# Kernel tuning notes

Measured on AMD Instinct MI355X. Metric: run time of the kernel, lower is better.

Reference implementation:

```python
import math
import numpy as np
import jax, jax.numpy as jnp
from jax import lax

D_MODEL = 1024
BATCH = 16
SEQ = 256
DEPTH = 2
DEC_BATCH = 2
DEC_SEQ = 1024
PAST_LEN = 512

GRID_W = 64
Q_BLOCK = 128
EPS = 1e-6
ROPE_BASE = 10000.0

MLA_HEADS = 8
MLA_Q_RANK = 256
MLA_KV_RANK = 128
MLA_NOPE = 64
MLA_ROPE = 32
MLA_V = 64
MLA_QK = MLA_NOPE + MLA_ROPE
RET_HEADS = 4
RET_DK = 64
RET_DV = 128
RET_CHUNK = 64
DIFF_HEADS = 4
DIFF_DH = 64
DIFF_W = DIFF_HEADS * 2 * DIFF_DH
RWKV_HEADS = 8
RWKV_HS = 64
RWKV_W = RWKV_HEADS * RWKV_HS
RWKV_W_LORA = 64
RWKV_A_LORA = 64
RWKV_G_LORA = 128
D_FF = 2816

EVEN_SIZES = (MLA_Q_RANK, MLA_KV_RANK, MLA_ROPE, RET_HEADS * RET_DK, RET_HEADS * RET_DK, RET_HEADS * RET_DV, RET_HEADS * RET_DV)
EVEN_IN = sum(EVEN_SIZES)
RWKV_SIZES = (RWKV_W, RWKV_W, RWKV_W, RWKV_W_LORA, RWKV_W_LORA, RWKV_A_LORA, RWKV_A_LORA, RWKV_G_LORA)
RWKV_IN = sum(RWKV_SIZES)
ODD_SIZES = (DIFF_W, DIFF_W, DIFF_W, RWKV_IN)
ODD_IN = sum(ODD_SIZES)


def rms_norm(x, g):
    xf = x.astype(jnp.float32)
    y = xf * lax.rsqrt(jnp.mean(jnp.square(xf), axis=-1, keepdims=True) + EPS)
    return (y * g.astype(jnp.float32)).astype(x.dtype)


def split_cols(x, sizes):
    idx = np.cumsum(sizes)[:-1].tolist()
    return jnp.split(x, idx, axis=-1)


def modulation(cond, ada_w, ada_b):
    m = (jax.nn.silu(cond) @ ada_w + ada_b)[:, None, :]
    return jnp.split(m, 6, axis=-1)


def axial_rope(row, col, rot_dim):
    n_freq = rot_dim // 4
    inv = ROPE_BASE ** (-jnp.arange(n_freq, dtype=jnp.float32) / n_freq)
    ang = jnp.concatenate([row.astype(jnp.float32)[:, None] * inv, col.astype(jnp.float32)[:, None] * inv], -1)
    return jnp.cos(ang), jnp.sin(ang)


def apply_rope(x, cos, sin):
    shape = (x.shape[1],) + (1,) * (x.ndim - 3) + (cos.shape[-1],)
    cos, sin = cos.reshape(shape), sin.reshape(shape)
    xf = x.astype(jnp.float32)
    x1, x2 = xf[..., 0::2], xf[..., 1::2]
    out = jnp.stack([x1 * cos - x2 * sin, x1 * sin + x2 * cos], -1).reshape(x.shape)
    return out.astype(x.dtype)


def rope_tail(x, cos, sin):
    r = 2 * cos.shape[-1]
    return jnp.concatenate([x[..., :-r], apply_rope(x[..., -r:], cos, sin)], -1)


def centred_neighbours(x):
    xp = jnp.pad(x, ((0, 0), (1, 1), (0, 0)))
    return 0.5 * (xp[:, :-2] + xp[:, 2:])


def dwconv3(x, w, b):
    xp = jnp.pad(x, ((0, 0), (1, 1), (0, 0)))
    return xp[:, :-2] * w[0] + x * w[1] + xp[:, 2:] * w[2] + b


def attend_blocks(q, k, v):
    b, nq, h, dq = q.shape
    nb = nq // Q_BLOCK
    scale = dq ** -0.5
    qb = jnp.moveaxis(q.reshape(b, nb, Q_BLOCK, h, dq), 1, 0)

    def one_block(qi):
        s = jnp.einsum('bqhd,bkhd->bhqk', qi, k).astype(jnp.float32) * scale
        p = jax.nn.softmax(s, axis=-1).astype(v.dtype)
        return jnp.einsum('bhqk,bkhe->bqhe', p, v)

    o = lax.map(one_block, qb)
    return jnp.moveaxis(o, 0, 1).reshape(b, nq, h, v.shape[-1])


def diff_attend_blocks(q, k, v, lam):
    b, nq, h, _, d = q.shape
    nb = nq // Q_BLOCK
    scale = d ** -0.5
    qb = jnp.moveaxis(q.reshape(b, nb, Q_BLOCK, h, 2, d), 1, 0)

    def one_block(qi):
        s = jnp.einsum('bqhcd,bkhcd->bchqk', qi, k).astype(jnp.float32) * scale
        p = jax.nn.softmax(s, axis=-1)
        w = (p[:, 0] - lam * p[:, 1]).astype(v.dtype)
        return jnp.einsum('bhqk,bkhe->bqhe', w, v)

    o = lax.map(one_block, qb)
    return jnp.moveaxis(o, 0, 1).reshape(b, nq, h, v.shape[-1])


def retention_chunks(q, k, v, log_g, s0):
    b, n, h, _ = q.shape
    dv = v.shape[-1]
    nc = n // RET_CHUNK

    def chunks(t):
        return jnp.moveaxis(t.astype(jnp.float32).reshape(b, nc, RET_CHUNK, h, t.shape[-1]), 1, 0)

    pos = jnp.arange(RET_CHUNK, dtype=jnp.float32)
    diff = pos[:, None] - pos[None, :]
    intra = jnp.where(diff >= 0, jnp.exp(log_g[:, None, None] * jnp.maximum(diff, 0.0)), 0.0)
    q_dec = jnp.exp(log_g[None, :] * (pos[:, None] + 1.0))
    k_dec = jnp.exp(log_g[None, :] * (RET_CHUNK - 1.0 - pos[:, None]))
    c_dec = jnp.exp(log_g * RET_CHUNK)

    def step(state, inp):
        qc, kc, vc = inp
        scores = jnp.einsum('bihd,bjhd->bhij', qc, kc) * intra
        o = jnp.einsum('bhij,bjhe->bihe', scores, vc) + jnp.einsum('bihd,bhde->bihe', qc * q_dec[:, :, None], state)
        state = state * c_dec[:, None, None] + jnp.einsum('bjhd,bjhe->bhde', kc * k_dec[:, :, None], vc)
        return state, o

    state, o = lax.scan(step, s0.astype(jnp.float32), (chunks(q), chunks(k), chunks(v)))
    return jnp.moveaxis(o, 0, 1).reshape(b, n, h, dv), state


def retention_bidir(q, k, v, decay_logit, s0f, s0b):
    log_g = -jax.nn.softplus(-decay_logit.astype(jnp.float32))
    o_f, s_f = retention_chunks(q, k, v, log_g[0], s0f)
    o_b, s_b = retention_chunks(q[:, ::-1], k[:, ::-1], v[:, ::-1], log_g[1], s0b)
    return o_f + o_b[:, ::-1], s_f, s_b


def rwkv7_scan(r, decay, k, v, kk, a, s0):
    def step(state, inp):
        r_t, w_t, k_t, v_t, kk_t, a_t = inp
        sa = jnp.einsum('bhvk,bhk->bhv', state, kk_t)
        state = (state * w_t[:, :, None, :] - sa[..., None] * (kk_t * a_t)[:, :, None, :]
                 + v_t[..., None] * k_t[:, :, None, :])
        return state, jnp.einsum('bhvk,bhk->bhv', state, r_t)

    xs = tuple(jnp.moveaxis(t, 1, 0) for t in (r, decay, k, v, kk, a))
    state, y = lax.scan(step, s0.astype(jnp.float32), xs)
    return jnp.moveaxis(y, 0, 1), state


def rwkv_inputs(p, mu, w0, w_up, a0, a_up, g_up, k_k, k_a):
    b, n, _ = p.shape
    p = p + (centred_neighbours(p) - p) * mu
    r, k, v, wdf, wdb, adf, adb, gd = split_cols(p, RWKV_SIZES)
    hs = (b, n, RWKV_HEADS, RWKV_HS)
    r, k, v = (t.astype(jnp.float32).reshape(hs) for t in (r, k, v))
    kk = k * k_k.reshape(RWKV_HEADS, RWKV_HS)
    kk = kk * lax.rsqrt(jnp.sum(kk * kk, axis=-1, keepdims=True) + EPS)
    g = jax.nn.sigmoid(gd) @ g_up
    dirs = []
    for d, (wd, ad) in enumerate(((wdf, adf), (wdb, adb))):
        pre = (w0[d] + jnp.tanh(wd) @ w_up[d]).astype(jnp.float32)
        decay = jnp.exp(-jnp.exp(-jax.nn.softplus(-pre) - 0.5)).reshape(hs)
        a = jax.nn.sigmoid((a0[d] + ad @ a_up[d]).astype(jnp.float32)).reshape(hs)
        k_d = k * (1.0 + (a - 1.0) * k_a.reshape(RWKV_HEADS, RWKV_HS))
        dirs.append((decay, a, k_d))
    return r, v, kk, g, dirs


def rwkv_mix(rw, s0f, s0b, r_k, gn):
    r, v, kk, g, dirs = rw
    (w_f, a_f, k_f), (w_b, a_b, k_b) = dirs
    b, n = r.shape[:2]
    y_f, s_f = rwkv7_scan(r, w_f, k_f, v, kk, a_f, s0f)
    y_b, s_b = rwkv7_scan(r[:, ::-1], w_b[:, ::-1], k_b[:, ::-1], v[:, ::-1], kk[:, ::-1], a_b[:, ::-1], s0b)
    y = rms_norm(y_f + y_b[:, ::-1], gn.reshape(RWKV_HEADS, RWKV_HS))
    bonus = (jnp.sum(r * k_f * r_k, -1, keepdims=True) + jnp.sum(r * k_b * r_k, -1, keepdims=True)) * v
    return (y + bonus).reshape(b, n, RWKV_W) * g, s_f, s_b


def mla_keys_values(ckv, krope, w_ukv, kn):
    b, n, _ = ckv.shape
    kv = (ckv @ w_ukv).reshape(b, n, MLA_HEADS, MLA_NOPE + MLA_V)
    k_nope, v = kv[..., :MLA_NOPE], kv[..., MLA_NOPE:]
    k_rope = jnp.broadcast_to(krope[:, :, None, :], (b, n, MLA_HEADS, MLA_ROPE))
    return rms_norm(jnp.concatenate([k_nope, k_rope], -1), kn), v


def even_inputs(h, pe):
    w_in, q_norm, kv_norm, w_uq, w_ukv, qn, kn = pe[:7]
    b, n, _ = h.shape
    cq, ckv, krope, rq, rk, rv, rg = split_cols(h @ w_in, EVEN_SIZES)
    q = rms_norm((rms_norm(cq, q_norm) @ w_uq).reshape(b, n, MLA_HEADS, MLA_QK), qn)
    ckv = rms_norm(ckv, kv_norm)
    k, v = mla_keys_values(ckv, krope, w_ukv, kn)
    rq = rq.reshape(b, n, RET_HEADS, RET_DK)
    rk = rk.reshape(b, n, RET_HEADS, RET_DK) * (RET_DK ** -0.5)
    rv = rv.reshape(b, n, RET_HEADS, RET_DV)
    return q, k, v, ckv, krope, rq, rk, rv, rg


def even_output(mla_o, ret_o, rg, ret_gn, dtype):
    b, n = mla_o.shape[:2]
    ret = jax.nn.silu(rg) * rms_norm(ret_o, ret_gn.reshape(RET_HEADS, RET_DV)).reshape(b, n, -1)
    return jnp.concatenate([mla_o.reshape(b, n, -1).astype(dtype), ret.astype(dtype)], -1)


def even_context(h, pe):
    q, k, v, ckv, krope, rq, rk, rv, rg = even_inputs(h, pe)
    mla_o = attend_blocks(q, k, v)
    s0 = jnp.zeros((h.shape[0], RET_HEADS, RET_DK, RET_DV), jnp.float32)
    ret_o, s_f, s_b = retention_bidir(rq, rk, rv, pe[7], s0, s0)
    out = even_output(mla_o, ret_o, rg, pe[8], h.dtype)
    return out, ckv, krope, jnp.stack([s_f, s_b], 1).astype(h.dtype)


def even_latent(h, ckv_c, krope_c, st, pe, cos, sin):
    q, k, v, _, _, rq, rk, rv, rg = even_inputs(h, pe)
    q, k = rope_tail(q, cos, sin), rope_tail(k, cos, sin)
    k_c, v_c = mla_keys_values(ckv_c, krope_c, pe[4], pe[6])
    mla_o = attend_blocks(q, jnp.concatenate([k, k_c], 1), jnp.concatenate([v, v_c], 1))
    ret_o, _, _ = retention_bidir(rq, rk, rv, pe[7], st[:, 0], st[:, 1])
    return even_output(mla_o, ret_o, rg, pe[8], h.dtype)


def odd_inputs(h, po):
    w_in, qn, kn = po[:3]
    b, n, _ = h.shape
    dq, dk, dv, p = split_cols(h @ w_in, ODD_SIZES)
    q = rms_norm(dq.reshape(b, n, DIFF_HEADS, 2, DIFF_DH), qn)
    k = rms_norm(dk.reshape(b, n, DIFF_HEADS, 2, DIFF_DH), kn)
    v = dv.reshape(b, n, DIFF_HEADS, 2 * DIFF_DH)
    rw = rwkv_inputs(p, *po[5:13])
# ... rest of the reference not shown
```

## Files before the change

kernel.hip:

```cpp
#include <hip/hip_runtime.h>
#include <cstdio>
#include <cstdint>

#define LAS __attribute__((address_space(3)))
typedef unsigned short bf16_t;
typedef short bf16x8 __attribute__((ext_vector_type(8)));
typedef short bf16x4 __attribute__((ext_vector_type(4)));
typedef float f32x4 __attribute__((ext_vector_type(4)));
typedef float f32x2 __attribute__((ext_vector_type(2)));
typedef unsigned u32x2 __attribute__((ext_vector_type(2)));
typedef unsigned u32x4 __attribute__((ext_vector_type(4)));

#define REP_MASK 0u
#define ATT_REP 0
#define SCAN_REP 0
#ifndef CHUNKED_SCAN
#define CHUNKED_SCAN 1
#endif
#ifndef ONE_LAUNCH
#define ONE_LAUNCH 1
#endif

constexpr int NTHREADS = 512;
constexpr int LDS_BYTES = 144 * 1024;
// ... 265 lines not shown
            for (int n = 0; n < 2; ++n) E(pm * 128 + wr * 64 + m * 16 + fr, pn * 128 + wc * 32 + n * 16 + 4 * fq, acc[m][n]);
    }
#undef GS_STAGE
}

constexpr int HTB = 128 * 64 * 2;
struct BigDesc { const bf16_t* A; const bf16_t* Bt; int lda, ldb, nM, nN, nKS, Ksp; };
struct BUnit { int pm, pn, ks; };
__device__ __forceinline__ bool big_next(const BigDesc& g, int i, int G, int c, BUnit& u) {
    const int nNp = g.nN * g.nKS, nwg = g.nM * nNp;
    const long L = (long)i * G + c; if (L >= nwg) return false;
    int wgid = (int)L; { const int q = nwg / 8, r = nwg % 8, xcd = wgid % 8, off = wgid / 8; wgid = (xcd < r ? xcd * (q + 1) : r * (q + 1) + (xcd - r) * q) + off; }
    const int nig = 8 * nNp, gid = wgid / nig, fm = gid * 8, gsz = (g.nM - fm) < 8 ? (g.nM - fm) : 8;
    u.pm = fm + ((wgid % nig) % gsz); const int pnp = (wgid % nig) / gsz; u.pn = pnp / g.nKS; u.ks = pnp % g.nKS; return true;
}
__device__ __forceinline__ int perm32(int rho) { const int n = rho >> 4, i = rho & 15; return 8 * (i >> 2) + 4 * n + (i & 3); }
template <bool PERM, class Epi>
__device__ __forceinline__ void gemm_big(const Frame& F, const BigDesc g, const Epi& E) {
    LAS unsigned char* lds = F.lds;
    const int tid = F.tid, wid = F.wave, lane = F.lane, wr = wid >> 2, wc = wid & 3, fr = lane & 15, fq = lane >> 4;
    const int nt = g.Ksp / 64;
    unsigned voffA[2], voffB[2];
#pragma unroll
    for (int i = 0; i < 2; ++i) { int R, C; stage_rc(tid * 16 + i * 8192, R, C); const int Rb = PERM ? ((R & ~31) + perm32(R & 31)) : R; voffA[i] = (unsigned)(R * g.lda + C) * 2u; voffB[i] = (unsigned)(Rb * g.ldb + C) * 2u; }
    const size_t kstep = (size_t)(64 * 2);
    const size_t hstepA = (size_t)128 * g.lda * 2, hstepB = (size_t)128 * g.ldb * 2;
    const unsigned ldsw = (unsigned)wid * 1024u;
    const int aoff = lds_byte(wr * 64 + fr, fq * 8), boff = lds_byte(wc * 32 + fr, fq * 8);
#define PG8_SA(b, h) (((b) * 2 + (h)) * HTB)
#define PG8_SB(b, h) ((4 + (b) * 2 + (h)) * HTB)
#define PG8_STAGE(bufoff, gbase, voff) do { _Pragma("unroll") for (int _i = 0; _i < 2; ++_i) \
        __builtin_amdgcn_global_load_lds((const unsigned*)((const char*)(gbase) + (voff)[_i]), (LAS unsigned*)(lds + (bufoff) + ldsw + _i * 8192), 16, 0, 0); } while (0)
#define PG8_LDA(dst, b, h) do { _Pragma("unroll") for (int m = 0; m < 4; ++m) _Pragma("unroll") for (int k = 0; k < 2; ++k) dst[m][k] = *(const LAS bf16x8*)(lds + PG8_SA(b, h) + aoff + m * 2048 + k * 1024); } while (0)
#define PG8_LDB(dst, b, h) do { _Pragma("unroll") for (int n = 0; n < 2; ++n) _Pragma("unroll") for (int k = 0; k < 2; ++k) dst[n][k] = *(const LAS bf16x8*)(lds + PG8_SB(b, h) + boff + n * 2048 + k * 1024); } while (0)
#define PG8_MMA(ai, bj, At, Bt) do { __builtin_amdgcn_s_setprio(1); _Pragma("unroll") for (int m = 0; m < 4; ++m) _Pragma("unroll") for (int n = 0; n < 2; ++n) _Pragma("unroll") for (int k = 0; k < 2; ++k) \
        acc[ai][bj][m][n] = __builtin_amdgcn_mfma_f32_16x16x32_bf16(Bt[n][k], At[m][k], acc[ai][bj][m][n], 0, 0, 0); __builtin_amdgcn_s_setprio(0); } while (0)
#define PG8_WAIT_V(n) asm volatile("s_waitcnt vmcnt(" #n ")" ::: "memory")
#define PG8_WAIT_L(n) asm volatile("s_waitcnt lgkmcnt(" #n ")" ::: "memory")
#define PG8_BAR __builtin_amdgcn_s_barrier()
#define PG8_SCHED __builtin_amdgcn_sched_barrier(0)
#define PG8_UA(u) ((const char*)g.A + (size_t)(u).pm * 2 * hstepA + (size_t)(u).ks * g.Ksp * 2)
#define PG8_UB(u) ((const char*)g.Bt + (size_t)(u).pn * 2 * hstepB + (size_t)(u).ks * g.Ksp * 2)
    BUnit cur, nxt; int ui = 0;
    if (!big_next(g, 0, F.G, F.bid, cur)) return;
    f32x4 acc[2][2][4][2];
#pragma unroll
    for (int a = 0; a < 2; ++a)
#pragma unroll
        for (int b = 0; b < 2; ++b)
#pragma unroll
            for (int m = 0; m < 4; ++m)
#pragma unroll
                for (int n = 0; n < 2; ++n) acc[a][b][m][n] = (f32x4){0.f, 0.f, 0.f, 0.f};
    bf16x8 At[4][2], B0[2][2], B1[2][2];
    const char* cA = PG8_UA(cur); const char* cB = PG8_UB(cur);
    PG8_STAGE(PG8_SB(0, 0), cB, voffB); PG8_STAGE(PG8_SB(0, 1), cB + hstepB, voffB); PG8_STAGE(PG8_SA(0, 0), cA, voffA); PG8_STAGE(PG8_SA(0, 1), cA + hstepA, voffA);
    if (wr == 1) PG8_BAR;
    PG8_WAIT_V(2); PG8_BAR;
    PG8_STAGE(PG8_SB(1, 0), cB + kstep, voffB); PG8_STAGE(PG8_SA(1, 0), cA + kstep, voffA); PG8_STAGE(PG8_SB(1, 1), cB + hstepB + kstep, voffB);
    PG8_WAIT_V(6); PG8_BAR;
    for (;;) {
        const bool has_next = big_next(g, ui + 1, F.G, F.bid, nxt);
        const char* nA = has_next ? PG8_UA(nxt) : cA; const char* nB = has_next ? PG8_UB(nxt) : cB;
        for (int t = 0; t < nt; t += 2) {
            const bool last = (t == nt - 2);
            const char* a1 = cA + (size_t)(t + 1) * kstep;
            const char* a2 = last ? nA : cA + (size_t)(t + 2) * kstep; const char* b2 = last ? nB : cB + (size_t)(t + 2) * kstep;
            const char* a3 = a2 + kstep; const char* b3 = b2 + kstep;
            PG8_LDB(B0, 0, 0); PG8_LDB(B1, 0, 1); PG8_SCHED; PG8_LDA(At, 0, 0); PG8_STAGE(PG8_SA(1, 1), a1 + hstepA, voffA);
            PG8_WAIT_V(8); PG8_WAIT_L(0); PG8_BAR; PG8_MMA(0, 0, At, B0); PG8_MMA(0, 1, At, B1); PG8_BAR; PG8_SCHED;
            PG8_LDA(At, 0, 1); PG8_STAGE(PG8_SB(0, 0), b2, voffB); PG8_STAGE(PG8_SB(0, 1), b2 + hstepB, voffB); PG8_STAGE(PG8_SA(0, 0), a2, voffA);
            PG8_WAIT_V(8); PG8_WAIT_L(0); PG8_BAR; PG8_MMA(1, 0, At, B0); PG8_MMA(1, 1, At, B1); PG8_BAR; PG8_SCHED;
            PG8_LDB(B0, 1, 0); PG8_LDB(B1, 1, 1); PG8_SCHED; PG8_LDA(At, 1, 0); PG8_STAGE(PG8_SA(0, 1), a2 + hstepA, voffA);
            PG8_WAIT_V(8); PG8_WAIT_L(0); PG8_BAR; PG8_MMA(0, 0, At, B0); PG8_MMA(0, 1, At, B1); PG8_BAR; PG8_SCHED;
            PG8_LDA(At, 1, 1); PG8_STAGE(PG8_SB(1, 0), b3, voffB); PG8_STAGE(PG8_SB(1, 1), b3 + hstepB, voffB); PG8_STAGE(PG8_SA(1, 0), a3, voffA);
            PG8_WAIT_V(8); PG8_WAIT_L(0); PG8_BAR; PG8_MMA(1, 0, At, B0); PG8_MMA(1, 1, At, B1); PG8_BAR; PG8_SCHED;
        }
        if (wr == 0) PG8_BAR;
        {
            const int row0 = cur.pm * 256 + wr * 64 + fr, col0 = cur.pn * 256 + wc * 32 + (PERM ? 8 : 4) * fq;
#pragma unroll
            for (int ai = 0; ai < 2; ++ai)
#pragma unroll
                for (int m = 0; m < 4; ++m)
#pragma unroll
                    for (int bj = 0; bj < 2; ++bj) {
                        if constexpr (PERM) E.e8(row0 + ai * 128 + m * 16, col0 + bj * 128, acc[ai][bj][m][0], acc[ai][bj][m][1], cur.ks);
                        else {
#pragma unroll
                            for (int n = 0; n < 2; ++n) E(row0 + ai * 128 + m * 16, col0 + bj * 128 + n * 16, acc[ai][bj][m][n], cur.ks);
                        }
                    }
        }
        if (!has_next) break;
#pragma unroll
        for (int a = 0; a < 2; ++a)
#pragma unroll
            for (int b = 0; b < 2; ++b)
#pragma unroll
                for (int m = 0; m < 4; ++m)
#pragma unroll
                    for (int n = 0; n < 2; ++n) acc[a][b][m][n] = (f32x4){0.f, 0.f, 0.f, 0.f};
        cur = nxt; cA = nA; cB = nB; ++ui;
        if (wr == 1) PG8_BAR;
    }
    PG8_WAIT_V(0);
    PG8_BAR;
#undef PG8_SA
#undef PG8_SB
#undef PG8_STAGE
#undef PG8_LDA
#undef PG8_LDB
#undef PG8_MMA
#undef PG8_WAIT_V
#undef PG8_WAIT_L
#undef PG8_BAR
#undef PG8_SCHED
#undef PG8_UA
#undef PG8_UB
}

__device__ __forceinline__ void upgate_tile(int pm, int& rowbase, int& vlo, int& vhi, bool& first, bool& last) {
    if (pm < 16) { rowbase = pm * 256; vlo = 0; vhi = 255; first = true; last = true; return; }
    const int s = (pm - 16) / 5, i = (pm - 16) % 5;
    const int start = i == 0 ? 0 : (i == 1 ? 254 : (i == 2 ? 508 : (i == 3 ? 762 : 768)));
    rowbase = NCTX + s * 1024 + start; first = i == 0; last = i == 4;
    vlo = i == 0 ? 0 : (i == 4 ? 249 : 1); vhi = i == 4 ? 255 : 254;
}
__device__ __forceinline__ void gemm_upgate(const Frame& F, const bf16_t* A, const bf16_t* Bt, const float* cw, const float* cb, bf16_t* ACT) {
    LAS unsigned char* lds = F.lds;
    const int tid = F.tid, wid = F.wave, lane = F.lane, wr = wid >> 2, wc = wid & 3, fr = lane & 15, fq = lane >> 4;
    constexpr int K = 1024, nt = K / 64, UP = 528;
    BigDesc g{A, Bt, K, K, 26, 22, 1, K};
    unsigned voffA[2], voffB[2];
#pragma unroll
    for (int i = 0; i < 2; ++i) { int R, C; stage_rc(tid * 16 + i * 8192, R, C); voffA[i] = (unsigned)(R * K + C) * 2u; voffB[i] = voffA[i]; }
    const size_t kstep = (size_t)(64 * 2), hstep = (size_t)128 * K * 2;
    const unsigned ldsw = (unsigned)wid * 1024u;
    const int aoff = lds_byte(wr * 64 + fr, fq * 8), boff = lds_byte(wc * 32 + fr, fq * 8);
#define PG8_SA(b, h) (((b) * 2 + (h)) * HTB)
#define PG8_SB(b, h) ((4 + (b) * 2 + (h)) * HTB)
#define PG8_STAGE(bufoff, gbase, voff) do { _Pragma("unroll") for (int _i = 0; _i < 2; ++_i) \
        __builtin_amdgcn_global_load_lds((const unsigned*)((const char*)(gbase) + (voff)[_i]), (LAS unsigned*)(lds + (bufoff) + ldsw + _i * 8192), 16, 0, 0); } while (0)
#define PG8_LDA(dst, b, h) do { _Pragma("unroll") for (int m = 0; m < 4; ++m) _Pragma("unroll") for (int k = 0; k < 2; ++k) dst[m][k] = *(const LAS bf16x8*)(lds + PG8_SA(b, h) + aoff + m * 2048 + k * 1024); } while (0)
#define PG8_LDB(dst, b, h) do { _Pragma("unroll") for (int n = 0; n < 2; ++n) _Pragma("unroll") for (int k = 0; k < 2; ++k) dst[n][k] = *(const LAS bf16x8*)(lds + PG8_SB(b, h) + boff + n * 2048 + k * 1024); } while (0)
#define PG8_MMA(ai, bj, At, Bt_) do { __builtin_amdgcn_s_setprio(1); _Pragma("unroll") for (int m = 0; m < 4; ++m) _Pragma("unroll") for (int n = 0; n < 2; ++n) _Pragma("unroll") for (int k = 0; k < 2; ++k) \
        acc[ai][bj][m][n] = __builtin_amdgcn_mfma_f32_16x16x32_bf16(Bt_[n][k], At[m][k], acc[ai][bj][m][n], 0, 0, 0); __builtin_amdgcn_s_setprio(0); } while (0)
#define PG8_WAIT_V(n) asm volatile("s_waitcnt vmcnt(" #n ")" ::: "memory")
#define PG8_WAIT_L(n) asm volatile("s_waitcnt lgkmcnt(" #n ")" ::: "memory")
#define PG8_BAR __builtin_amdgcn_s_barrier()
#define PG8_SCHED __builtin_amdgcn_sched_barrier(0)
    for (int ui = 0;; ++ui) {
        BUnit cur;
        if (!big_next(g, ui, F.G, F.bid, cur)) break;
        int rowbase; { int a_, b_; bool c_, d_; upgate_tile(cur.pm, rowbase, a_, b_, c_, d_); }
        f32x4 acc[2][2][4][2];
#pragma unroll
        for (int a = 0; a < 2; ++a)
#pragma unroll
            for (int b = 0; b < 2; ++b)
#pragma unroll
                for (int m = 0; m < 4; ++m)
#pragma unroll
                    for (int n = 0; n < 2; ++n) acc[a][b][m][n] = (f32x4){0.f, 0.f, 0.f, 0.f};
        bf16x8 At[4][2], B0[2][2], B1[2][2];
        const char* cA = (const char*)A + (size_t)rowbase * K * 2; const char* cB = (const char*)Bt + (size_t)cur.pn * 2 * hstep;
        PG8_STAGE(PG8_SB(0, 0), cB, voffB); PG8_STAGE(PG8_SB(0, 1), cB + hstep, voffB); PG8_STAGE(PG8_SA(0, 0), cA, voffA); PG8_STAGE(PG8_SA(0, 1), cA + hstep, voffA);
        if (wr == 1) PG8_BAR;
        PG8_WAIT_V(2); PG8_BAR;
        PG8_STAGE(PG8_SB(1, 0), cB + kstep, voffB); PG8_STAGE(PG8_SA(1, 0), cA + kstep, voffA); PG8_STAGE(PG8_SB(1, 1), cB + hstep + kstep, voffB);
        PG8_WAIT_V(6); PG8_BAR;
        for (int t = 0; t < nt; t += 2) {
            const bool last = (t == nt - 2);
            const char* a1 = cA + (size_t)(t + 1) * kstep;
            const char* a2 = last ? cA : cA + (size_t)(t + 2) * kstep; const char* b2 = last ? cB : cB + (size_t)(t + 2) * kstep;
            const char* a3 = a2 + kstep; const char* b3 = b2 + kstep;
            PG8_LDB(B0, 0, 0); PG8_LDB(B1, 0, 1); PG8_SCHED; PG8_LDA(At, 0, 0); PG8_STAGE(PG8_SA(1, 1), a1 + hstep, voffA);
            PG8_WAIT_V(8); PG8_WAIT_L(0); PG8_BAR; PG8_MMA(0, 0, At, B0); PG8_MMA(0, 1, At, B1); PG8_BAR; PG8_SCHED;
            PG8_LDA(At, 0, 1); PG8_STAGE(PG8_SB(0, 0), b2, voffB); PG8_STAGE(PG8_SB(0, 1), b2 + hstep, voffB); PG8_STAGE(PG8_SA(0, 0), a2, voffA);
            PG8_WAIT_V(8); PG8_WAIT_L(0); PG8_BAR; PG8_MMA(1, 0, At, B0); PG8_MMA(1, 1, At, B1); PG8_BAR; PG8_SCHED;
            PG8_LDB(B0, 1, 0); PG8_LDB(B1, 1, 1); PG8_SCHED; PG8_LDA(At, 1, 0); PG8_STAGE(PG8_SA(0, 1), a2 + hstep, voffA);
            PG8_WAIT_V(8); PG8_WAIT_L(0); PG8_BAR; PG8_MMA(0, 0, At, B0); PG8_MMA(0, 1, At, B1); PG8_BAR; PG8_SCHED;
            PG8_LDA(At, 1, 1); PG8_STAGE(PG8_SB(1, 0), b3, voffB); PG8_STAGE(PG8_SB(1, 1), b3 + hstep, voffB); PG8_STAGE(PG8_SA(1, 0), a3, voffA);
            PG8_WAIT_V(8); PG8_WAIT_L(0); PG8_BAR; PG8_MMA(1, 0, At, B0); PG8_MMA(1, 1, At, B1); PG8_BAR; PG8_SCHED;
        }
        if (wr == 0) PG8_BAR;
        PG8_WAIT_V(0); PG8_BAR;
        asm volatile("" ::: "memory");
#pragma unroll
        for (int ai = 0; ai < 2; ++ai)
#pragma unroll
            for (int m = 0; m < 4; ++m)
#pragma unroll
                for (int bj = 0; bj < 2; ++bj)
#pragma unroll
                    for (int n = 0; n < 2; ++n) {
                        const f32x4 v = acc[ai][bj][m][n]; u32x2 w; w.x = pack2(v[0], v[1]); w.y = pack2(v[2], v[3]);
                        *(LAS u32x2*)(lds + (ai * 128 + wr * 64 + m * 16 + fr) * UP + (bj * 128 + wc * 32 + n * 16 + 4 * fq) * 2) = w;
                    }
        __syncthreads();
        __builtin_amdgcn_sched_barrier(0);
        int vlo, vhi; { int rb_; bool c_, d_; upgate_tile(cur.pm, rb_, vlo, vhi, c_, d_); }
        {
            const int c = (tid & 15) * 8, r0 = (tid >> 4) * 8;
            const int ca = cur.pn * 128 + c, cbn = 2816 + cur.pn * 128 + c;
            float wa[3][8], wb[3][8], ba8[8], bb8[8];
#pragma unroll
            for (int q = 0; q < 2; ++q) {
#pragma unroll
                for (int tp = 0; tp < 3; ++tp) {
                    const f32x4 x = *(const f32x4*)(cw + tp * 5632 + ca + q * 4), y = *(const f32x4*)(cw + tp * 5632 + cbn + q * 4);
#pragma unroll
                    for (int jj = 0; jj < 4; ++jj) { wa[tp][q * 4 + jj] = x[jj]; wb[tp][q * 4 + jj] = y[jj]; }
                }
                const f32x4 x = *(const f32x4*)(cb + ca + q * 4), y = *(const f32x4*)(cb + cbn + q * 4);
#pragma unroll
                for (int jj = 0; jj < 4; ++jj) { ba8[q * 4 + jj] = x[jj]; bb8[q * 4 + jj] = y[jj]; }
            }
            const bf16x8 z = (bf16x8){0, 0, 0, 0, 0, 0, 0, 0};
            bf16x8 ap, bp, ac, bc, an, bn;
            {
                const bool hp0 = r0 > 0;
                ap = hp0 ? *(const LAS bf16x8*)(lds + (r0 - 1) * UP + c * 2) : z; bp = hp0 ? *(const LAS bf16x8*)(lds + (r0 - 1) * UP + (128 + c) * 2) : z;
                ac = *(const LAS bf16x8*)(lds + r0 * UP + c * 2); bc = *(const LAS bf16x8*)(lds + r0 * UP + (128 + c) * 2);
            }
#pragma unroll 1
            for (int i = 0; i < 8; ++i) {
                const int r = r0 + i;
                const bool hn = r < 255;
                an = hn ? *(const LAS bf16x8*)(lds + (r + 1) * UP + c * 2) : z; bn = hn ? *(const LAS bf16x8*)(lds + (r + 1) * UP + (128 + c) * 2) : z;
                if (r >= vlo && r <= vhi) {
                    float ov[8];
#pragma unroll
                    for (int e = 0; e < 8; ++e) {
                        const float ua = bf2f((unsigned short)ap[e]) * wa[0][e] + bf2f((unsigned short)ac[e]) * wa[1][e] + bf2f((unsigned short)an[e]) * wa[2][e] + ba8[e];
                        const float ub = bf2f((unsigned short)bp[e]) * wb[0][e] + bf2f((unsigned short)bc[e]) * wb[1][e] + bf2f((unsigned short)bn[e]) * wb[2][e] + bb8[e];
                        ov[e] = siluf_(ua) * ub;
                    }
                    u32x4 w; w.x = pack2(ov[0], ov[1]); w.y = pack2(ov[2], ov[3]); w.z = pack2(ov[4], ov[5]); w.w = pack2(ov[6], ov[7]);
                    *(u32x4*)(ACT + (size_t)(rowbase + r) * 2816 + ca) = w;
                }
                ap = ac; bp = bc; ac = an; bc = bn;
            }
        }
        __syncthreads();
    }
#undef PG8_SA
#undef PG8_SB
#undef PG8_STAGE
#undef PG8_LDA
#undef PG8_LDB
#undef PG8_MMA
#undef PG8_WAIT_V
#undef PG8_WAIT_L
#undef PG8_BAR
#undef PG8_SCHED
}

struct CvtJob { const float* src; bf16_t* dst; int K, N, Npad, tiles, upperm; };
__device__ __forceinline__ void cvt_tile(const Frame& F, const CvtJob& j, int t) {
    LAS float* tile = (LAS float*)F.lds;
    const int tk = j.K / 64, kt = t % tk, ntile = t / tk, k0 = kt * 64, n0 = ntile * 64;
    const int tid = F.tid;
    {
        const int r = tid >> 4, c4 = (tid & 15) * 4;
#pragma unroll
        for (int i = 0; i < 2; ++i) {
            const int kr = r + 32 * i;
            f32x4 v = (f32x4){0.f, 0.f, 0.f, 0.f};
            if (n0 + c4 < j.N) v = *(const f32x4*)(j.src + (size_t)(k0 + kr) * j.N + n0 + c4);
            tile[kr * 65 + c4 + 0] = v[0]; tile[kr * 65 + c4 + 1] = v[1]; tile[kr * 65 + c4 + 2] = v[2]; tile[kr * 65 + c4 + 3] = v[3];
        }
    }
    __syncthreads();
    {
        const int n = tid >> 3, kq = (tid & 7) * 8;
        u32x4 w;
        w.x = pack2(tile[(kq + 0) * 65 + n], tile[(kq + 1) * 65 + n]); w.y = pack2(tile[(kq + 2) * 65 + n], tile[(kq + 3) * 65 + n]);
        w.z = pack2(tile[(kq + 4) * 65 + n], tile[(kq + 5) * 65 + n]); w.w = pack2(tile[(kq + 6) * 65 + n], tile[(kq + 7) * 65 + n]);
        const int drow = j.upperm ? (n0 < 2816 ? (n0 >> 7) * 256 + (n0 & 127) : ((n0 - 2816) >> 7) * 256 + 128 + ((n0 - 2816) & 127)) + n : n0 + n;
        *(u32x4*)(j.dst + (size_t)drow * j.K + k0 + kq) = w;
    }
    __syncthreads();
}

__device__ __forceinline__ void cvt_group(const Frame& F, const PRef& p, int group, int bfirst, int nb, int rot0) {
    if (F.bid < bfirst || F.bid >= bfirst + nb) return;
    unsigned char* ws = p.ws();
    const int vb = F.bid - bfirst;
    int rot = rot0;
#define CVT(srcp, dstoff, K_, N_, Npad_) do { CvtJob jb; jb.src = (srcp); jb.dst = (bf16_t*)(ws + (dstoff)); jb.K = (K_); jb.N = (N_); jb.Npad = (Npad_); jb.tiles = ((K_) / 64) * ((Npad_) / 64); jb.upperm = ((N_) == 5632); \
        for (int t = (vb + nb - (rot % nb)) % nb; t < jb.tiles; t += nb) cvt_tile(F, jb, t); rot += jb.tiles; } while (0)
    if (group == 0) {
        CVT(p.in(19), WS_WAIN, 1024, 1952, 2048);
        CVT(p.in(22), WS_WUQ, 256, 768, 768);
        CVT(p.in(23), WS_WUKV, 128, 1024, 1024);
    } else if (group == 1) {
        CVT(p.in(14), WS_WOUT, 1024, 1024, 1024);
        CVT(p.in(15), WS_WUP, 1024, 5632, 5632);
    } else if (group == 3) {
        CVT(p.in(18), WS_WDN, 2816, 1024, 1024);
    } else {
        CVT(p.in(28), WS_WBIN, 1024, 3456, 3584);
        CVT(p.in(14) + (size_t)1024 * 1024, WS_WOUT + (size_t)1024 * 1024 * 2, 1024, 1024, 1024);
        CVT(p.in(15) + (size_t)1024 * 5632, WS_WUP + (size_t)5632 * 1024 * 2, 1024, 5632, 5632);
        CVT(p.in(18) + (size_t)2816 * 1024, WS_WDN + (size_t)1024 * 2816 * 2, 2816, 1024, 1024);
        CVT(p.in(35), WS_WWUP, 64, 512, 512);
        CVT(p.in(35) + 64 * 512, WS_WWUP + 512 * 64 * 2, 64, 512, 512);
        CVT(p.in(37), WS_WAUP, 64, 512, 512);
        CVT(p.in(37) + 64 * 512, WS_WAUP + 512 * 64 * 2, 64, 512, 512);
        CVT(p.in(38), WS_WGUP, 128, 512, 512);
    }
#undef CVT
}
__device__ __forceinline__ void phase_prep(const Frame& F, const PRef& p) {
    unsigned char* ws = p.ws();
    {
        LAS float* sc = (LAS float*)F.lds;
        LAS float* red = sc + 3 * 1024;
        for (int i = F.tid; i < 3 * 1024; i += NTHREADS) {
            const int c = i >> 10, k = i & 1023;
            const float v = c == 0 ? p.in(9)[k] : p.in(8)[(c - 1) * 1024 + k];
            sc[i] = siluf_(v);
        }
        __syncthreads();
        float* mod = (float*)(ws + WS_MOD);
        FOR_UNITS(u, 192, 0) {
            const int l = u / 96, n0 = (u % 96) * 64, col = F.tid & 63, kg = F.tid >> 6;
            const float* w = p.in(10) + (size_t)l * 1024 * 6144 + (size_t)(kg * 128) * 6144 + n0 + col;
            float a0 = 0.f, a1 = 0.f, a2 = 0.f;
#pragma unroll 8
            for (int k = 0; k < 128; ++k) { const float wv = w[(size_t)k * 6144]; const int kk = kg * 128 + k; a0 += sc[kk] * wv; a1 += sc[1024 + kk] * wv; a2 += sc[2048 + kk] * wv; }
            red[(kg * 3 + 0) * 64 + col] = a0; red[(kg * 3 + 1) * 64 + col] = a1; red[(kg * 3 + 2) * 64 + col] = a2;
            __syncthreads();
            if (F.tid < 192) {
                const int c = F.tid >> 6, cc = F.tid & 63; float s = 0.f;
#pragma unroll
                for (int q = 0; q < 8; ++q) s += red[(q * 3 + c) * 64 + cc];
                mod[(size_t)(l * 3 + c) * 6144 + n0 + cc] = s + p.in(11)[l * 6144 + n0 + cc];
            }
            __syncthreads();
        }
    }
    cvt_group(F, p, 0, 0, F.G, 192);
}

__device__ __forceinline__ void phase_norm(const Frame& F, const float* xa, const float* xb, const bf16_t* part, const float* gate, float* xout,
                                           const float* g, const float* sc, const float* sh, bf16_t* hb, bool do_norm) {
    const int nw = F.G * 8;
    for (int row = F.bid * 8 + F.wave; row < NTOK; row += nw) {
        const float* x = row < NCTX ? xa + (size_t)row * 1024 : xb + (size_t)(row - NCTX) * 1024;
        const int c = cond_of(row);
        f32x4 v[4]; float ss = 0.f;
#pragma unroll
        for (int i = 0; i < 4; ++i) {
            const int col = i * 256 + F.lane * 4;
            v[i] = *(const f32x4*)(x + col);
            if (part) {
                const u32x2 q0 = *(const u32x2*)(part + (size_t)row * 1024 + col), q1 = *(const u32x2*)(part + (size_t)NTOK * 1024 + (size_t)row * 1024 + col);
                const f32x4 ps = (f32x4){bf2f(q0.x & 0xffffu) + bf2f(q1.x & 0xffffu), bf2f(q0.x >> 16) + bf2f(q1.x >> 16), bf2f(q0.y & 0xffffu) + bf2f(q1.y & 0xffffu), bf2f(q0.y >> 16) + bf2f(q1.y >> 16)};
                const f32x4 gt = *(const f32x4*)(gate + c * 6144 + col);
                v[i] = v[i] + gt * ps;
                *(f32x4*)(xout + (size_t)row * 1024 + col) = v[i];
            }
            ss += v[i][0] * v[i][0] + v[i][1] * v[i][1] + v[i][2] * v[i][2] + v[i][3] * v[i][3];
        }
        if (!do_norm) continue;
        ss = wave_sum(ss);
        const float rstd = rsqrtf(ss * (1.0f / 1024.0f) + EPS);
#pragma unroll
        for (int i = 0; i < 4; ++i) {
            const int col = i * 256 + F.lane * 4;
            const f32x4 gg = *(const f32x4*)(g + col), s1 = *(const f32x4*)(sc + c * 6144 + col), s0 = *(const f32x4*)(sh + c * 6144 + col);
            f32x4 h;
#pragma unroll
            for (int j = 0; j < 4; ++j) h[j] = v[i][j] * rstd * gg[j] * (1.0f + s1[j]) + s0[j];
            u32x2 w; w.x = pack2(h[0], h[1]); w.y = pack2(h[2], h[3]);
            *(u32x2*)(hb + (size_t)row * 1024 + col) = w;
        }
    }
}

__device__ __forceinline__ void seq_of_unit384(int u, int& s, int& c, int& h, int& tok0, int& nc) {
// ... 1176 lines not shown
```

Baseline: 920.8 us.

## Split third round of up-gate GEMM tiles across two blocks by column half

When the grid has 256 blocks, the third work-unit round is split so that two blocks share one tile, each computing half of the up/gate columns. Each half-block stages a remapped B slice, skips the second B MMA group, and runs the conv/SiLU epilogue on 64 columns with 4 rows per thread. The goal is to balance the tail round, where otherwise only some blocks have work. This adds per-iteration branching and duplicates the A-tile loads across the paired blocks.

After: 911.7 us. No clear change (-1.0%).

```diff
diff --git a/kernel.hip b/kernel.hip
--- a/kernel.hip
+++ b/kernel.hip
@@ -441,7 +441,12 @@
 #define PG8_SCHED __builtin_amdgcn_sched_barrier(0)
     for (int ui = 0;; ++ui) {
         BUnit cur;
-        if (!big_next(g, ui, F.G, F.bid, cur)) break;
+        int hm = -1;
+        if (F.G == 256 && ui == 2) { if (F.bid >= 120 || !big_next(g, 2, F.G, F.bid >> 1, cur)) break; hm = F.bid & 1; }
+        else if (!big_next(g, ui, F.G, F.bid, cur)) break;
+        unsigned voffBh[2];
+#pragma unroll
+        for (int i = 0; i < 2; ++i) { int R, C; stage_rc(tid * 16 + i * 8192, R, C); const int Rs = hm < 0 ? R : R + 64 * hm + (R >= 64 ? 64 : 0); voffBh[i] = (unsigned)(Rs * K + C) * 2u; }
         int rowbase; { int a_, b_; bool c_, d_; upgate_tile(cur.pm, rowbase, a_, b_, c_, d_); }
         f32x4 acc[2][2][4][2];
 #pragma unroll
@@ -454,10 +459,10 @@
                     for (int n = 0; n < 2; ++n) acc[a][b][m][n] = (f32x4){0.f, 0.f, 0.f, 0.f};
         bf16x8 At[4][2], B0[2][2], B1[2][2];
         const char* cA = (const char*)A + (size_t)rowbase * K * 2; const char* cB = (const char*)Bt + (size_t)cur.pn * 2 * hstep;
-        PG8_STAGE(PG8_SB(0, 0), cB, voffB); PG8_STAGE(PG8_SB(0, 1), cB + hstep, voffB); PG8_STAGE(PG8_SA(0, 0), cA, voffA); PG8_STAGE(PG8_SA(0, 1), cA + hstep, voffA);
+        PG8_STAGE(PG8_SB(0, 0), cB, voffBh); PG8_STAGE(PG8_SB(0, 1), cB + hstep, voffB); PG8_STAGE(PG8_SA(0, 0), cA, voffA); PG8_STAGE(PG8_SA(0, 1), cA + hstep, voffA);
         if (wr == 1) PG8_BAR;
         PG8_WAIT_V(2); PG8_BAR;
-        PG8_STAGE(PG8_SB(1, 0), cB + kstep, voffB); PG8_STAGE(PG8_SA(1, 0), cA + kstep, voffA); PG8_STAGE(PG8_SB(1, 1), cB + hstep + kstep, voffB);
+        PG8_STAGE(PG8_SB(1, 0), cB + kstep, voffBh); PG8_STAGE(PG8_SA(1, 0), cA + kstep, voffA); PG8_STAGE(PG8_SB(1, 1), cB + hstep + kstep, voffB);
         PG8_WAIT_V(6); PG8_BAR;
         for (int t = 0; t < nt; t += 2) {
             const bool last = (t == nt - 2);
@@ -465,13 +470,13 @@
             const char* a2 = last ? cA : cA + (size_t)(t + 2) * kstep; const char* b2 = last ? cB : cB + (size_t)(t + 2) * kstep;
             const char* a3 = a2 + kstep; const char* b3 = b2 + kstep;
             PG8_LDB(B0, 0, 0); PG8_LDB(B1, 0, 1); PG8_SCHED; PG8_LDA(At, 0, 0); PG8_STAGE(PG8_SA(1, 1), a1 + hstep, voffA);
-            PG8_WAIT_V(8); PG8_WAIT_L(0); PG8_BAR; PG8_MMA(0, 0, At, B0); PG8_MMA(0, 1, At, B1); PG8_BAR; PG8_SCHED;
-            PG8_LDA(At, 0, 1); PG8_STAGE(PG8_SB(0, 0), b2, voffB); PG8_STAGE(PG8_SB(0, 1), b2 + hstep, voffB); PG8_STAGE(PG8_SA(0, 0), a2, voffA);
-            PG8_WAIT_V(8); PG8_WAIT_L(0); PG8_BAR; PG8_MMA(1, 0, At, B0); PG8_MMA(1, 1, At, B1); PG8_BAR; PG8_SCHED;
+            PG8_WAIT_V(8); PG8_WAIT_L(0); PG8_BAR; PG8_MMA(0, 0, At, B0); if (hm < 0) PG8_MMA(0, 1, At, B1); PG8_BAR; PG8_SCHED;
+            PG8_LDA(At, 0, 1); PG8_STAGE(PG8_SB(0, 0), b2, voffBh); PG8_STAGE(PG8_SB(0, 1), b2 + hstep, voffB); PG8_STAGE(PG8_SA(0, 0), a2, voffA);
+            PG8_WAIT_V(8); PG8_WAIT_L(0); PG8_BAR; PG8_MMA(1, 0, At, B0); if (hm < 0) PG8_MMA(1, 1, At, B1); PG8_BAR; PG8_SCHED;
             PG8_LDB(B0, 1, 0); PG8_LDB(B1, 1, 1); PG8_SCHED; PG8_LDA(At, 1, 0); PG8_STAGE(PG8_SA(0, 1), a2 + hstep, voffA);
-            PG8_WAIT_V(8); PG8_WAIT_L(0); PG8_BAR; PG8_MMA(0, 0, At, B0); PG8_MMA(0, 1, At, B1); PG8_BAR; PG8_SCHED;
-            PG8_LDA(At, 1, 1); PG8_STAGE(PG8_SB(1, 0), b3, voffB); PG8_STAGE(PG8_SB(1, 1), b3 + hstep, voffB); PG8_STAGE(PG8_SA(1, 0), a3, voffA);
-            PG8_WAIT_V(8); PG8_WAIT_L(0); PG8_BAR; PG8_MMA(1, 0, At, B0); PG8_MMA(1, 1, At, B1); PG8_BAR; PG8_SCHED;
+            PG8_WAIT_V(8); PG8_WAIT_L(0); PG8_BAR; PG8_MMA(0, 0, At, B0); if (hm < 0) PG8_MMA(0, 1, At, B1); PG8_BAR; PG8_SCHED;
+            PG8_LDA(At, 1, 1); PG8_STAGE(PG8_SB(1, 0), b3, voffBh); PG8_STAGE(PG8_SB(1, 1), b3 + hstep, voffB); PG8_STAGE(PG8_SA(1, 0), a3, voffA);
+            PG8_WAIT_V(8); PG8_WAIT_L(0); PG8_BAR; PG8_MMA(1, 0, At, B0); if (hm < 0) PG8_MMA(1, 1, At, B1); PG8_BAR; PG8_SCHED;
         }
         if (wr == 0) PG8_BAR;
         PG8_WAIT_V(0); PG8_BAR;
@@ -484,6 +489,7 @@
                 for (int bj = 0; bj < 2; ++bj)
 #pragma unroll
                     for (int n = 0; n < 2; ++n) {
+                        if (bj == 1 && hm >= 0) continue;
                         const f32x4 v = acc[ai][bj][m][n]; u32x2 w; w.x = pack2(v[0], v[1]); w.y = pack2(v[2], v[3]);
                         *(LAS u32x2*)(lds + (ai * 128 + wr * 64 + m * 16 + fr) * UP + (bj * 128 + wc * 32 + n * 16 + 4 * fq) * 2) = w;
                     }
@@ -491,8 +497,8 @@
         __builtin_amdgcn_sched_barrier(0);
         int vlo, vhi; { int rb_; bool c_, d_; upgate_tile(cur.pm, rb_, vlo, vhi, c_, d_); }
         {
-            const int c = (tid & 15) * 8, r0 = (tid >> 4) * 8;
-            const int ca = cur.pn * 128 + c, cbn = 2816 + cur.pn * 128 + c;
+            const int c = hm < 0 ? (tid & 15) * 8 : (tid & 7) * 8, r0 = hm < 0 ? (tid >> 4) * 8 : (tid >> 3) * 4, nrow = hm < 0 ? 8 : 4, boffc = hm < 0 ? 128 : 64;
+            const int ca = cur.pn * 128 + (hm < 0 ? 0 : 64 * hm) + c, cbn = 2816 + ca;
             float wa[3][8], wb[3][8], ba8[8], bb8[8];
 #pragma unroll
             for (int q = 0; q < 2; ++q) {
@@ -510,14 +516,14 @@
             bf16x8 ap, bp, ac, bc, an, bn;
             {
                 const bool hp0 = r0 > 0;
-                ap = hp0 ? *(const LAS bf16x8*)(lds + (r0 - 1) * UP + c * 2) : z; bp = hp0 ? *(const LAS bf16x8*)(lds + (r0 - 1) * UP + (128 + c) * 2) : z;
-                ac = *(const LAS bf16x8*)(lds + r0 * UP + c * 2); bc = *(const LAS bf16x8*)(lds + r0 * UP + (128 + c) * 2);
+                ap = hp0 ? *(const LAS bf16x8*)(lds + (r0 - 1) * UP + c * 2) : z; bp = hp0 ? *(const LAS bf16x8*)(lds + (r0 - 1) * UP + (boffc + c) * 2) : z;
+                ac = *(const LAS bf16x8*)(lds + r0 * UP + c * 2); bc = *(const LAS bf16x8*)(lds + r0 * UP + (boffc + c) * 2);
             }
 #pragma unroll 1
-            for (int i = 0; i < 8; ++i) {
+            for (int i = 0; i < nrow; ++i) {
                 const int r = r0 + i;
                 const bool hn = r < 255;
-                an = hn ? *(const LAS bf16x8*)(lds + (r + 1) * UP + c * 2) : z; bn = hn ? *(const LAS bf16x8*)(lds + (r + 1) * UP + (128 + c) * 2) : z;
+                an = hn ? *(const LAS bf16x8*)(lds + (r + 1) * UP + c * 2) : z; bn = hn ? *(const LAS bf16x8*)(lds + (r + 1) * UP + (boffc + c) * 2) : z;
                 if (r >= vlo && r <= vhi) {
                     float ov[8];
 #pragma unroll
```
